# Kernel optimization log

Measured on AMD Instinct MI355X. Metric: run time of the kernel, lower is better.

Reference implementation:

```python
import math
import jax
import jax.numpy as jnp
from jax import lax
import numpy as np

D_MODEL = 1024
BATCH = 32
SEQ = 256
DEPTH = 4
DEC_BATCH = 2
DEC_SEQ = 2048
PAST_LEN = 512

GRID_W = 64
N_MIXERS = 3
D_INNER = 2 * D_MODEL
N_S5_LAYERS = (DEPTH + 2) // 3
N_POOL_LAYERS = (DEPTH + 1) // 3
N_MLA_LAYERS = DEPTH // 3
S5_GROUP = 16
S5_GROUPS = D_INNER // S5_GROUP
S5_STATE = 64
POOL_WINDOWS = (2, 4, 8, 16)
POOL_GROUPS = len(POOL_WINDOWS)
POOL_GROUP_W = D_INNER // POOL_GROUPS
MLA_HEADS = 16
MLA_NOPE = 128
MLA_ROPE = 64
MLA_V = 128
MLA_Q_RANK = 256
MLA_KV_RANK = 128
ROPE_THETA = 10000.0
ATTN_BLOCK = 128
NORM_EPS = 1e-6


def _f32(t):
    return t.astype(jnp.float32)


def _rmsnorm(x, g):
    xf = _f32(x)
    y = xf * lax.rsqrt(jnp.mean(xf * xf, axis=-1, keepdims=True) + NORM_EPS)
    return (y * _f32(g)).astype(x.dtype)


def _ada(cond, w, b):
    m = jax.nn.silu(cond) @ w + b
    return jnp.split(m, 3, axis=-1)


def _lin_rec(left, right):
    a_l, b_l = left
    a_r, b_r = right
    return a_r * a_l, a_r * b_l + b_r


def _s5_mixer(h, h0_re, h0_im, w_in, lam_re, lam_im, log_step, b_re, b_im, c_re, c_im,
              d_skip, glu_w, glu_b, w_out):
    bsz, n_tok, _ = h.shape
    u, z = jnp.split(h @ w_in, 2, axis=-1)
    uf = _f32(u)
    ug = uf.reshape(bsz, n_tok, S5_GROUPS, S5_GROUP).astype(jnp.complex64)
    y = _f32(d_skip) * uf
    fin_re, fin_im = [], []
    for dirn in range(2):
        lam = lax.complex(_f32(lam_re[dirn]), _f32(lam_im[dirn]))
        step = jnp.exp(_f32(log_step[dirn]))[:, None]
        lam_bar = jnp.exp(lam * step)
        b_bar = ((lam_bar - 1.0) / lam)[..., None] * lax.complex(_f32(b_re[dirn]), _f32(b_im[dirn]))
        c_mat = lax.complex(_f32(c_re[dirn]), _f32(c_im[dirn]))
        bu = jnp.einsum('blgc,gpc->blgp', ug, b_bar)
        h0 = lax.complex(_f32(h0_re[:, dirn]), _f32(h0_im[:, dirn]))
        edge = 0 if dirn == 0 else n_tok - 1
        bu = bu.at[:, edge].add(lam_bar * h0)
        a = jnp.broadcast_to(lam_bar, (1, n_tok) + lam_bar.shape)
        _, states = lax.associative_scan(_lin_rec, (a, bu), axis=1, reverse=(dirn == 1))
        y = y + jnp.einsum('blgp,gcp->blgc', states, c_mat).real.reshape(bsz, n_tok, D_INNER)
        final = states[:, n_tok - 1 - edge]
        fin_re.append(final.real)
        fin_im.append(final.imag)
    y = jax.nn.gelu(y)
    y = y * jax.nn.sigmoid(y @ _f32(glu_w) + _f32(glu_b))
    out = (y.astype(h.dtype) * jax.nn.silu(z)) @ w_out
    return out, jnp.stack(fin_re, axis=1), jnp.stack(fin_im, axis=1)


def _pool_mixer(h, w_in, pool_w, pool_scale, w_out):
    bsz, n_tok, _ = h.shape
    u, z = jnp.split(h @ w_in, 2, axis=-1)
    ug = _f32(u).reshape(bsz, n_tok, POOL_GROUPS, POOL_GROUP_W)
    cs = jnp.concatenate([jnp.zeros_like(ug[:, :1]), jnp.cumsum(ug, axis=1)], axis=1)
    t = np.arange(n_tok)
    pooled = []
    for g, win in enumerate(POOL_WINDOWS):
        lo = win // 2
        start = np.clip(t - lo, 0, n_tok)
        end = np.clip(t - lo + win, 0, n_tok)
        cnt = (end - start).astype(np.float32)[:, None]
        csg = cs[:, :, g]
        pooled.append((csg[:, end] - csg[:, start]) / cnt - ug[:, :, g])
    p = jnp.stack(pooled, axis=2)
    m = jnp.einsum('blgc,gcd->blgd', p, _f32(pool_w)).reshape(bsz, n_tok, D_INNER)
    m = m * _f32(pool_scale)
    return (m.astype(h.dtype) * jax.nn.silu(z)) @ w_out


def _rope_2d(x, n_tok):
    rows = n_tok // GRID_W
    tok = jnp.arange(rows * GRID_W)
    row = (tok // GRID_W).astype(jnp.float32)
    col = (tok % GRID_W).astype(jnp.float32)
    axis_dim = MLA_ROPE // 2
    half = axis_dim // 2
    inv = ROPE_THETA ** (-jnp.arange(half, dtype=jnp.float32) / half)
    bshape = (n_tok,) + (1,) * (x.ndim - 3) + (half,)
    xf = _f32(x)
    out = []
    for i, pos in enumerate((row, col)):
        ang = (pos[:, None] * inv).reshape(bshape)
        cos, sin = jnp.cos(ang), jnp.sin(ang)
        seg = xf[..., i * axis_dim:(i + 1) * axis_dim]
        x1, x2 = seg[..., :half], seg[..., half:]
        out += [x1 * cos - x2 * sin, x1 * sin + x2 * cos]
    return jnp.concatenate(out, axis=-1).astype(x.dtype)


def _mla_project(h, w_in, q_norm, wq_b, kv_norm):
    bsz, n_tok, _ = h.shape
    splits = [MLA_Q_RANK, MLA_Q_RANK + MLA_KV_RANK, MLA_Q_RANK + MLA_KV_RANK + MLA_ROPE]
    q_a, ckv, kpe, z = jnp.split(h @ w_in, splits, axis=-1)
    q = (_rmsnorm(q_a, q_norm) @ wq_b).reshape(bsz, n_tok, MLA_HEADS, MLA_NOPE + MLA_ROPE)
    return q[..., :MLA_NOPE], q[..., MLA_NOPE:], _rmsnorm(ckv, kv_norm), kpe, z


def _mla_expand(ckv_n, wkv_b):
    bsz, n_tok, _ = ckv_n.shape
    kv = (ckv_n @ wkv_b).reshape(bsz, n_tok, MLA_HEADS, MLA_NOPE + MLA_V)
    return kv[..., :MLA_NOPE], kv[..., MLA_NOPE:]


def _mla_attend(q_nope, q_pe, k_nope, k_pe, v):
    bsz, n_q, n_h, _ = q_nope.shape
    qb = math.gcd(n_q, ATTN_BLOCK)
    nb = n_q // qb
    scale = (MLA_NOPE + MLA_ROPE) ** -0.5

    def to_blocks(t):
        return t.reshape((bsz, nb, qb) + t.shape[2:]).swapaxes(0, 1)

    def block(qs):
        qn, qp = qs
        s = jnp.einsum('bqhd,bkhd->bhqk', qn, k_nope) + jnp.einsum('bqhr,bkr->bhqk', qp, k_pe)
        p = jax.nn.softmax(_f32(s) * scale, axis=-1)
        return jnp.einsum('bhqk,bkhd->bqhd', p.astype(v.dtype), v)

    o = lax.map(block, (to_blocks(q_nope), to_blocks(q_pe)))
    return o.swapaxes(0, 1).reshape(bsz, n_q, n_h * MLA_V)


def _mla_context(h, w_in, q_norm, wq_b, kv_norm, wkv_b, w_out):
    q_nope, q_pe, ckv_n, kpe, z = _mla_project(h, w_in, q_norm, wq_b, kv_norm)
    k_nope, v = _mla_expand(ckv_n, wkv_b)
    o = _mla_attend(q_nope, q_pe, k_nope, kpe, v)
    return (o * jax.nn.silu(z)) @ w_out, ckv_n, kpe


def _mla_latent(h, ctx_ckv, ctx_kpe, w_in, q_norm, wq_b, kv_norm, wkv_b, w_out):
    n_tok = h.shape[1]
    q_nope, q_pe, ckv_n, kpe, z = _mla_project(h, w_in, q_norm, wq_b, kv_norm)
    q_pe = _rope_2d(q_pe, n_tok)
    kpe = _rope_2d(kpe, n_tok)
    k_nope, v = _mla_expand(jnp.concatenate([ctx_ckv.astype(ckv_n.dtype), ckv_n], axis=1), wkv_b)
    k_pe = jnp.concatenate([ctx_kpe.astype(kpe.dtype), kpe], axis=1)
    o = _mla_attend(q_nope, q_pe, k_nope, k_pe, v)
    return (o * jax.nn.silu(z)) @ w_out


def setup_inputs(seed: int = 0) -> dict:
    key = jax.random.key(seed)
    ks = iter(jax.random.split(key, 48))

    def nrm(shape, scale=1.0):
        return scale * jax.random.normal(next(ks), shape, jnp.float32)

    def gain(shape):
        return 1.0 + nrm(shape, 0.02)

    G, P, W, D = S5_GROUPS, S5_STATE, D_INNER, D_MODEL
    s5_lam_im = jnp.pi * jnp.arange(P, dtype=jnp.float32) + nrm((N_S5_LAYERS, 2, G, P), 0.01)
    s5_log_step = jax.random.uniform(next(ks), (N_S5_LAYERS, 2, G), jnp.float32,
                                     math.log(1e-3), math.log(1e-1))
    mla_in = MLA_Q_RANK + MLA_KV_RANK + MLA_ROPE + W
    return {
        'x_prompt': nrm((BATCH, SEQ, D)),
        'x_sample': nrm((DEC_BATCH, DEC_SEQ, D)),
        'state_s5_re': nrm((DEC_BATCH, N_S5_LAYERS, 2, G, P), 0.1),
        'state_s5_im': nrm((DEC_BATCH, N_S5_LAYERS, 2, G, P), 0.1),
        'cache_ckv': nrm((DEC_BATCH, N_MLA_LAYERS, PAST_LEN, MLA_KV_RANK)),
        'cache_kpe': nrm((DEC_BATCH, N_MLA_LAYERS, PAST_LEN, MLA_ROPE)),
        'c': nrm((DEC_BATCH, D)),
        'c_ctx': nrm((D,)),
        'norm_g': gain((DEPTH, D)),
        'ada_w': nrm((DEPTH, D, 3 * D), 0.5 * D ** -0.5),
        'ada_b': nrm((DEPTH, 3 * D), 0.02),
        'final_norm_g': gain((D,)),
        's5_w_in': nrm((N_S5_LAYERS, D, 2 * W), D ** -0.5),
        's5_lam_re': -0.5 + nrm((N_S5_LAYERS, 2, G, P), 0.01),
        's5_lam_im': s5_lam_im,
        's5_log_step': s5_log_step,
        's5_b_re': nrm((N_S5_LAYERS, 2, G, P, S5_GROUP), (2 * S5_GROUP) ** -0.5),
        's5_b_im': nrm((N_S5_LAYERS, 2, G, P, S5_GROUP), (2 * S5_GROUP) ** -0.5),
        's5_c_re': nrm((N_S5_LAYERS, 2, G, S5_GROUP, P), (2 * P) ** -0.5),
        's5_c_im': nrm((N_S5_LAYERS, 2, G, S5_GROUP, P), (2 * P) ** -0.5),
        's5_d': nrm((N_S5_LAYERS, W)),
        's5_glu_w': nrm((N_S5_LAYERS, W, W), W ** -0.5),
        's5_glu_b': nrm((N_S5_LAYERS, W), 0.02),
        's5_w_out': nrm((N_S5_LAYERS, W, D), W ** -0.5),
        'pool_w_in': nrm((N_POOL_LAYERS, D, 2 * W), D ** -0.5),
        'pool_w': nrm((N_POOL_LAYERS, POOL_GROUPS, POOL_GROUP_W, POOL_GROUP_W), POOL_GROUP_W ** -0.5),
        'pool_scale': 1.0 + nrm((N_POOL_LAYERS, W), 0.1),
        'pool_w_out': nrm((N_POOL_LAYERS, W, D), W ** -0.5),
        'mla_w_in': nrm((N_MLA_LAYERS, D, mla_in), D ** -0.5),
        'mla_q_norm': gain((N_MLA_LAYERS, MLA_Q_RANK)),
        'mla_wq_b': nrm((N_MLA_LAYERS, MLA_Q_RANK, MLA_HEADS * (MLA_NOPE + MLA_ROPE)), MLA_Q_RANK ** -0.5),
        'mla_kv_norm': gain((N_MLA_LAYERS, MLA_KV_RANK)),
        'mla_wkv_b': nrm((N_MLA_LAYERS, MLA_KV_RANK, MLA_HEADS * (MLA_NOPE + MLA_V)), MLA_KV_RANK ** -0.5),
        'mla_w_out': nrm((N_MLA_LAYERS, MLA_HEADS * MLA_V, D), (MLA_HEADS * MLA_V) ** -0.5),
    }


def reference(x_prompt, x_sample, state_s5_re, state_s5_im, cache_ckv, cache_kpe, c, c_ctx,
              norm_g, ada_w, ada_b, final_norm_g,
              s5_w_in, s5_lam_re, s5_lam_im, s5_log_step, s5_b_re, s5_b_im, s5_c_re, s5_c_im,
              s5_d, s5_glu_w, s5_glu_b, s5_w_out,
              pool_w_in, pool_w, pool_scale, pool_w_out,
              mla_w_in, mla_q_norm, mla_wq_b, mla_kv_norm, mla_wkv_b, mla_w_out):
    xp, xs = x_prompt, x_sample
    zero_state = jnp.zeros((xp.shape[0], 2, S5_GROUPS, S5_STATE), jnp.float32)
    new_re, new_im, new_ckv, new_kpe = [], [], [], []
    for layer in range(DEPTH):
        kind = layer % N_MIXERS
        j = layer // N_MIXERS
        sh_p, sc_p, g_p = _ada(c_ctx, ada_w[layer], ada_b[layer])
        sh_s, sc_s, g_s = [t[:, None] for t in _ada(c, ada_w[layer], ada_b[layer])]
        hp = _rmsnorm(xp, norm_g[layer]) * (1 + sc_p) + sh_p
        hs = _rmsnorm(xs, norm_g[layer]) * (1 + sc_s) + sh_s
        if kind == 0:
            prm = (s5_w_in[j], s5_lam_re[j], s5_lam_im[j], s5_log_step[j], s5_b_re[j], s5_b_im[j],
                   s5_c_re[j], s5_c_im[j], s5_d[j], s5_glu_w[j], s5_glu_b[j], s5_w_out[j])
            yp, fin_re, fin_im = _s5_mixer(hp, zero_state, zero_state, *prm)
            ys, _, _ = _s5_mixer(hs, state_s5_re[:, j], state_s5_im[:, j], *prm)
            new_re.append(fin_re)
            new_im.append(fin_im)
        elif kind == 1:
            prm = (pool_w_in[j], pool_w[j], pool_scale[j], pool_w_out[j])
            yp = _pool_mixer(hp, *prm)
            ys = _pool_mixer(hs, *prm)
# ... rest of the reference not shown
```

## Files before the change

### kernel.hip

```cpp
#include <hip/hip_runtime.h>
#include <hip/hip_cooperative_groups.h>
#include <cstdio>
namespace cg = cooperative_groups;

#ifndef MK_SINGLE
#define MK_SINGLE 1
#endif

typedef unsigned short u16;
using bf16x8 = __attribute__((ext_vector_type(8))) short;
using f32x4  = __attribute__((ext_vector_type(4))) float;
using u16x4  = __attribute__((ext_vector_type(4))) unsigned short;
using u16x8  = __attribute__((ext_vector_type(8))) unsigned short;

struct Params {
  const float *x_prompt, *x_sample, *st_re, *st_im, *cache_ckv, *cache_kpe, *c, *c_ctx;
  const float *norm_g, *ada_w, *ada_b, *final_g;
  const float *s5_w_in, *s5_lam_re, *s5_lam_im, *s5_log_step, *s5_b_re, *s5_b_im, *s5_c_re, *s5_c_im;
  const float *s5_d, *s5_glu_w, *s5_glu_b, *s5_w_out;
  const float *pool_w_in, *pool_w, *pool_scale, *pool_w_out;
  const float *mla_w_in, *mla_q_norm, *mla_wq_b, *mla_kv_norm, *mla_wkv_b, *mla_w_out;
  float* out;
  char* ws;
};

constexpr size_t MiB = 1ull << 20;
constexpr size_t OFF_W = 0, OFF_A = 20 * MiB, OFF_B = 116 * MiB, OFF_C = 164 * MiB, OFF_M = 212 * MiB,
                 OFF_H = 228 * MiB;
constexpr size_t OFF_BAR = OFF_M + 512 * 1024;
constexpr size_t OFF_MOD = OFF_M, OFF_QAN = OFF_M + 1 * MiB, OFF_KB = OFF_M + 7 * MiB, OFF_VT = OFF_M + 12 * MiB;
constexpr size_t W_WIN = OFF_W, W_GLU = OFF_W + 8 * MiB, W_POOLW = OFF_W + 8 * MiB, W_WQ = OFF_W + 6 * MiB,
                 W_WUV = OFF_W + 8 * MiB, W_WOUT = OFF_W + 16 * MiB;
constexpr size_t A_QA = OFF_A + 72 * MiB, A_CKVF = OFF_A + 84 * MiB, A_KPEF = OFF_A + 90 * MiB;
constexpr size_t B_WST = OFF_B, B_WBIG = OFF_B + 16 * MiB;

constexpr int OUT_RE = 12582912, OUT_IM = 13631488, OUT_CKV = 14680064, OUT_KPE = 15728640;

#define NT_TOK 12288
#define LDS_BYTES 147456

__device__ __forceinline__ u16 f2bf(float f) {
  unsigned u = __float_as_uint(f);
  u += 0x7fffu + ((u >> 16) & 1u);
  return (u16)(u >> 16);
}
__device__ __forceinline__ float bf2f(u16 h) { return __uint_as_float(((unsigned)h) << 16); }
__device__ __forceinline__ float fsigmoid(float x) { return 1.f / (1.f + __expf(-x)); }
__device__ __forceinline__ float fsilu(float x) { return x * fsigmoid(x); }
__device__ __forceinline__ float fgelu(float x) {
  float y = 0.7978845608028654f * (x + 0.044715f * x * x * x);
  float t = 1.f - 2.f / (__expf(2.f * y) + 1.f);
  return 0.5f * x * (1.f + t);
}
__device__ __forceinline__ float2 cis_rev(double rev) {
  double f = rev - rint(rev);
  float ff = (float)f;
  return make_float2(__builtin_amdgcn_cosf(ff), __builtin_amdgcn_sinf(ff));
}
__device__ __forceinline__ float wave_sum(float v) {
#pragma unroll
  for (int o = 32; o > 0; o >>= 1) v += __shfl_xor(v, o);
  return v;
}
__device__ __forceinline__ int cond_of_row(int row) { return row < 8192 ? 0 : 1 + ((row - 8192) >> 11); }
__device__ __forceinline__ u16x4 pack4(f32x4 v) {
  u16x4 r;
  r[0] = f2bf(v[0]); r[1] = f2bf(v[1]); r[2] = f2bf(v[2]); r[3] = f2bf(v[3]);
  return r;
}

__device__ __forceinline__ size_t blkA(int row, int k, int KT) { return ((size_t)((row >> 8) * KT + (k >> 6)) * 256 + (row & 255)) * 64 + (k & 63); }
__device__ __forceinline__ size_t blkB(int n, int k, int KT) { return ((size_t)((n >> 7) * KT + (k >> 6)) * 128 + (n & 127)) * 64 + (k & 63); }
__device__ __forceinline__ size_t ugaddr(int tok, int ch) { return ((size_t)((ch >> 4) * 768 + (tok >> 4))) * 256 + (tok & 15) * 16 + (ch & 15); }
__device__ __forceinline__ size_t xaddr(int row, int g, int col) { return ((((size_t)g * 6 + (row >> 7)) * 4 + (col >> 6)) * 128 + (row & 127)) * 64 + (col & 63); }

#define WAIT_VM(n) asm volatile("s_waitcnt vmcnt(" #n ")" ::: "memory")
#define BARRIER()                        \
  do {                                   \
    asm volatile("" ::: "memory");       \
    __builtin_amdgcn_s_barrier();        \
    asm volatile("" ::: "memory");       \
  } while (0)

__device__ __forceinline__ void glds16(const void* g, char* l) {
  __builtin_amdgcn_global_load_lds((const unsigned*)g, (unsigned*)l, 16, 0, 0);
}

template <int WM, int WN, bool LINA, bool LINB, int MI = 4, class AF, class BF>
__device__ __forceinline__ void gemm_loop(char* lds, int nk, AF af, BF bf, f32x4 (&acc)[MI][4], int ksa = 64, int ksb = 64) {
  constexpr int BM = WM * MI * 16, BN = WN * 64;
  constexpr int NA = BM / 64, NB = BN / 64, NG = NA + NB;
  constexpr int STG = (BM + BN) * 128;
  static_assert(3 * STG <= LDS_BYTES, "lds");
  static_assert(NG <= 2 * MI, "glds slots");
  const int tid = threadIdx.x, lane = tid & 63, wid = tid >> 6;
  const int wr = wid / WN, wc = wid % WN, fr = lane & 15, fq = lane >> 4;
  const int srow = tid >> 3;
  const int skc = ((tid & 7) ^ (srow & 7)) * 8;
#pragma unroll
  for (int mi = 0; mi < MI; ++mi)
#pragma unroll
// ... 54 lines not shown
      if (g < H1) { if (pf) glds_one(g, kt + 2, nbase); }
      __builtin_amdgcn_sched_barrier(0);
    }
    asm volatile("s_waitcnt lgkmcnt(0)" ::: "memory");
    if (pf) { asm volatile("s_waitcnt vmcnt(%0)" ::"n"(H1) : "memory"); } else { WAIT_VM(0); }
    BARRIER();
    if (kt + 1 < nk) {
      const char* na = lds + nxt * STG + rowoffA;
      const char* nbp = lds + nxt * STG + rowoffB;
#pragma unroll
      for (int m2 = 0; m2 < MI; ++m2) a0[m2] = *(const bf16x8*)(na + m2 * 2048 + off0);
#pragma unroll
      for (int n2 = 0; n2 < 4; ++n2) b0[n2] = *(const bf16x8*)(nbp + n2 * 2048 + off0);
    }
    __builtin_amdgcn_sched_barrier(0);
#pragma unroll
    for (int g = 0; g < MI; ++g) {
#pragma unroll
      for (int ni = 0; ni < 4; ++ni)
        acc[g][ni] = __builtin_amdgcn_mfma_f32_16x16x32_bf16(b1[ni], a1[g], acc[g][ni], 0, 0, 0);
      __builtin_amdgcn_sched_barrier(0);
      if (H1 + g < NG) { if (pf) glds_one(H1 + g, kt + 2, nbase); }
      __builtin_amdgcn_sched_barrier(0);
    }
    cur = nxt;
  }
}

template <int MI, class AF, class BF>
__device__ __forceinline__ void gemm_loop2(char* lds, int nk, AF af, BF bf, f32x4 (&acc)[MI][4], int ksa, int ksb) {
  constexpr int BM = 2 * MI * 16, BN = 256;
  constexpr int NA = BM / 64, NB = BN / 64, NG = NA + NB;
  constexpr int STG = (BM + BN) * 128;
  static_assert(2 * STG <= LDS_BYTES, "lds");
  static_assert(NG <= 2 * MI, "glds slots");
  const int tid = threadIdx.x, lane = tid & 63, wid = tid >> 6;
  const int wr = wid >> 2, wc = wid & 3, fr = lane & 15, fq = lane >> 4;
  const int srow = tid >> 3;
  const int skc = ((tid & 7) ^ (srow & 7)) * 8;
#pragma unroll
  for (int mi = 0; mi < MI; ++mi)
#pragma unroll
    for (int ni = 0; ni < 4; ++ni) acc[mi][ni] = f32x4{0.f, 0.f, 0.f, 0.f};
  const u16* pa[NA];
  const u16* pb[NB];
#pragma unroll
  for (int i = 0; i < NA; ++i) pa[i] = af(srow + i * 64, skc);
#pragma unroll
  for (int i = 0; i < NB; ++i) pb[i] = bf(srow + i * 64, skc);
  auto glds_one = [&](int i, int kt, char* base) {
    if (i < NA) glds16(pa[i] + kt * ksa, base + i * 8192);
    else glds16(pb[i - NA] + kt * ksb, base + BM * 128 + (i - NA) * 8192);
  };
  {
    char* base = lds + tid * 16;
#pragma unroll
    for (int i = 0; i < NG; ++i) glds_one(i, 0, base);
  }
  const int rowoffA = (wr * (MI * 16) + fr) * 128, rowoffB = BM * 128 + (wc * 64 + fr) * 128;
  for (int kt = 0; kt < nk; ++kt) {
    const int cur = kt & 1;
    WAIT_VM(0);
    BARRIER();
    const bool pf = kt + 1 < nk;
    char* nbase = lds + (cur ^ 1) * STG + tid * 16;
    const char* sa = lds + cur * STG + rowoffA;
    const char* sb = lds + cur * STG + rowoffB;
#pragma unroll
    for (int ks = 0; ks < 2; ++ks) {
      const int off = ((ks * 4 + fq) ^ (fr & 7)) << 4;
      bf16x8 a[MI], b[4];
#pragma unroll
      for (int mi = 0; mi < MI; ++mi) a[mi] = *(const bf16x8*)(sa + mi * 2048 + off);
#pragma unroll
      for (int ni = 0; ni < 4; ++ni) b[ni] = *(const bf16x8*)(sb + ni * 2048 + off);
      __builtin_amdgcn_sched_barrier(0);
#pragma unroll
      for (int g = 0; g < MI; ++g) {
#pragma unroll
        for (int ni = 0; ni < 4; ++ni)
          acc[g][ni] = __builtin_amdgcn_mfma_f32_16x16x32_bf16(b[ni], a[g], acc[g][ni], 0, 0, 0);
        __builtin_amdgcn_sched_barrier(0);
        if (ks * MI + g < NG) { if (pf) glds_one(ks * MI + g, kt + 1, nbase); }
        __builtin_amdgcn_sched_barrier(0);
      }
    }
  }
  BARRIER();
}

#define EPI2_LOOP(MI_)                                                           \
  const int _lane = threadIdx.x & 63, _wid = threadIdx.x >> 6;                   \
  const int _wr = _wid >> 2, _wc = _wid & 3, _fr = _lane & 15, _fq = _lane >> 4; \
  _Pragma("unroll") for (int mi = 0; mi < (MI_); ++mi) _Pragma("unroll") for (int ni = 0; ni < 4; ++ni)
#define EPI2_ROW(m0, MI_) ((m0) + _wr * ((MI_) * 16) + mi * 16 + _fr)
#define EPI2_COL(n0) ((n0) + _wc * 64 + ni * 16 + _fq * 4)

#define EPI_LOOP(WM_, WN_)                                                       \
  const int _lane = threadIdx.x & 63, _wid = threadIdx.x >> 6;                   \
  const int _wr = _wid / (WN_), _wc = _wid % (WN_), _fr = _lane & 15, _fq = _lane >> 4; \
  _Pragma("unroll") for (int mi = 0; mi < 4; ++mi) _Pragma("unroll") for (int ni = 0; ni < 4; ++ni)
#define EPI_ROW(m0) ((m0) + _wr * 64 + mi * 16 + _fr)
#define EPI_COL(n0) ((n0) + _wc * 64 + ni * 16 + _fq * 4)

__device__ __forceinline__ void ada_item(const Params& p, int item, char* lds) {
  const int tid = threadIdx.x;
  const int layer = item / 48, n0 = (item % 48) * 64;
  float* sc = (float*)lds;
  float* red = sc + 3072;
  for (int i = tid; i < 3072; i += 512) {
    int cond = i >> 10, k = i & 1023;
    float v = cond == 0 ? p.c_ctx[k] : p.c[(cond - 1) * 1024 + k];
    sc[i] = fsilu(v);
  }
  __syncthreads();
  const int cq = tid & 15, kg = tid >> 4;
// ... 17 lines not shown
#pragma unroll
    for (int e = 0; e < 4; ++e) red[(kg * 3 + c) * 64 + cq * 4 + e] = a[c][e];
  __syncthreads();
  if (tid < 192) {
    int cond = tid >> 6, nn = tid & 63;
    float sum = 0.f;
#pragma unroll 8
    for (int g = 0; g < 32; ++g) sum += red[(g * 3 + cond) * 64 + nn];
    sum += p.ada_b[layer * 3072 + n0 + nn];
    ((float*)(p.ws + OFF_MOD))[(layer * 3 + cond) * 3072 + n0 + nn] = sum;
  }
  __syncthreads();
}

template <int KR>
__device__ __forceinline__ void conv_tile(const float* src, int ld, int k0, int n0, u16* dst, int ldd, int drow0, char* lds, int blkKT = 0) {
  float* t = (float*)lds;
  const int tid = threadIdx.x;
  float4 v[KR / 32];
#pragma unroll
  for (int i = 0; i < KR / 32; ++i) {
    int kk = (tid >> 4) + i * 32, n4 = (tid & 15) * 4;
    v[i] = *(const float4*)(src + (size_t)(k0 + kk) * ld + n0 + n4);
  }
#pragma unroll
  for (int i = 0; i < KR / 32; ++i) {
    int kk = (tid >> 4) + i * 32, n4 = (tid & 15) * 4;
    t[kk * 65 + n4 + 0] = v[i].x; t[kk * 65 + n4 + 1] = v[i].y; t[kk * 65 + n4 + 2] = v[i].z; t[kk * 65 + n4 + 3] = v[i].w;
  }
  __syncthreads();
#pragma unroll
  for (int r = 0; r < KR / 64; ++r) {
    int i = tid >> 3, kc = (tid & 7) * 8 + r * 64;
    u16x8 o;
#pragma unroll
    for (int q = 0; q < 8; ++q) o[q] = f2bf(t[(kc + q) * 65 + i]);
    if (blkKT) {
      const int n = drow0 + i;
      *(u16x8*)(dst + ((size_t)((n >> 7) * blkKT + ((k0 + kc) >> 6)) * 128 + (n & 127)) * 64 + (kc & 63)) = o;
    } else {
      *(u16x8*)(dst + (size_t)(drow0 + i) * ldd + k0 + kc) = o;
    }
  }
  __syncthreads();
}

__device__ __forceinline__ void conv_item(const Params& p, int layer, int it, char* lds) {
  const int kind = layer % 3, j = layer / 3;
  if (kind == 0) {
    if (it < 256) {
      int kt = it >> 6, nt = it & 63;
      conv_tile<256>(p.s5_w_in + (size_t)j * 1024 * 4096, 4096, kt * 256, nt * 64, (u16*)(p.ws + W_WIN), 1024, nt * 64, lds, 16);
    } else if (it < 512) {
      int t = it - 256, kt = t >> 5, nt = t & 31;
      conv_tile<256>(p.s5_glu_w + (size_t)j * 2048 * 2048, 2048, kt * 256, nt * 64, (u16*)(p.ws + W_GLU), 2048, nt * 64, lds, 32);
    } else {
      int t = it - 512, kt = t >> 4, nt = t & 15;
      conv_tile<256>(p.s5_w_out + (size_t)j * 2048 * 1024, 1024, kt * 256, nt * 64, (u16*)(p.ws + W_WOUT), 2048, nt * 64, lds, 32);
    }
  } else if (kind == 1) {
    if (it < 256) {
      int kt = it >> 6, nt = it & 63;
      conv_tile<256>(p.pool_w_in + (size_t)j * 1024 * 4096, 4096, kt * 256, nt * 64, (u16*)(p.ws + W_WIN), 1024, nt * 64, lds, 16);
    } else if (it < 320) {
      int t = it - 256, g = t >> 4, r = t & 15, kt = r >> 3, nt = r & 7;
      conv_tile<256>(p.pool_w + ((size_t)j * 4 + g) * 512 * 512, 512, kt * 256, nt * 64, (u16*)(p.ws + W_POOLW), 512,
                g * 512 + nt * 64, lds, 8);
    } else {
      int t = it - 320, kt = t >> 4, nt = t & 15;
// ... 26 lines not shown
  return p.out + (size_t)row * 1024;
}

__device__ __forceinline__ void norm_item(const Params& p, int layer, int item, char* lds) {
  const int tid = threadIdx.x, lane = tid & 63, wid = tid >> 6;
  float* ma = (float*)lds;
  float* mb = ma + 1024;
  const int row0 = item * 32;
  const int cond = cond_of_row(row0);
  const float* mod = (const float*)(p.ws + OFF_MOD) + (size_t)(layer * 3 + cond) * 3072;
  for (int i = tid; i < 1024; i += 512) {
    ma[i] = p.norm_g[layer * 1024 + i] * (1.f + mod[1024 + i]);
    mb[i] = mod[i];
  }
  __syncthreads();
  u16* h = (u16*)(p.ws + OFF_H);
#pragma unroll 1
  for (int i = 0; i < 4; ++i) {
    const int row = row0 + wid * 4 + i;
    const float* x = x_row(p, layer, row);
    float4 v[4];
    float ss = 0.f;
#pragma unroll
    for (int q = 0; q < 4; ++q) {
      v[q] = *(const float4*)(x + q * 256 + lane * 4);
      ss += v[q].x * v[q].x + v[q].y * v[q].y + v[q].z * v[q].z + v[q].w * v[q].w;
    }
    ss = wave_sum(ss);
    const float rstd = rsqrtf(ss * (1.f / 1024.f) + 1e-6f);
#pragma unroll
    for (int q = 0; q < 4; ++q) {
      const int c = q * 256 + lane * 4;
      float4 a = *(const float4*)(ma + c), b = *(const float4*)(mb + c);
      u16x4 o;
      o[0] = f2bf(v[q].x * rstd * a.x + b.x);
      o[1] = f2bf(v[q].y * rstd * a.y + b.y);
      o[2] = f2bf(v[q].z * rstd * a.z + b.z);
      o[3] = f2bf(v[q].w * rstd * a.w + b.w);
      *(u16x4*)(h + ((size_t)((row >> 8) * 16 + (c >> 6)) * 256 + (row & 255)) * 64 + (c & 63)) = o;
    }
  }
  __syncthreads();
}

__device__ __forceinline__ void derive_item(const Params& p, int j, int g, char* lds) {
  const int tid = threadIdx.x;
  float2* pw = (float2*)lds;
  float2* bb = pw + 2 * 17 * 64;
  float2* cc = bb + 2 * 64 * 16;
  float* kt = (float*)(cc + 2 * 16 * 64);
  for (int i = tid; i < 2 * 17 * 64; i += 512) {
    int pp = i & 63, k = (i >> 6) % 17, dir = i / (17 * 64);
    int li = ((j * 2 + dir) * 128 + g) * 64 + pp;
    float lr = p.s5_lam_re[li], lim = p.s5_lam_im[li];
    float st = __expf(p.s5_log_step[(j * 2 + dir) * 128 + g]);
    float mag = __expf((float)k * lr * st);
    float2 cs = cis_rev((double)k * (double)lim * (double)st * 0.15915494309189535);
    pw[i] = make_float2(mag * cs.x, mag * cs.y);
  }
  for (int i = tid; i < 2 * 16 * 64; i += 512) {
    int pp = i & 63, c = (i >> 6) & 15, dir = i >> 10;
    size_t ci = ((size_t)((j * 2 + dir) * 128 + g) * 16 + c) * 64 + pp;
    cc[i] = make_float2(p.s5_c_re[ci], p.s5_c_im[ci]);
  }
  __syncthreads();
  for (int i = tid; i < 2 * 64 * 16; i += 512) {
    int c = i & 15, pp = (i >> 4) & 63, dir = i >> 10;
    int li = ((j * 2 + dir) * 128 + g) * 64 + pp;
    float lr = p.s5_lam_re[li], lim = p.s5_lam_im[li];
    float2 lb = pw[(dir * 17 + 1) * 64 + pp];
    float nr = lb.x - 1.f, ni = lb.y;
    float den = 1.f / (lr * lr + lim * lim);
    float cr = (nr * lr + ni * lim) * den, ci = (ni * lr - nr * lim) * den;
    size_t bi = ((size_t)li) * 16 + c;
    float br = p.s5_b_re[bi], bim = p.s5_b_im[bi];
    bb[i] = make_float2(cr * br - ci * bim, cr * bim + ci * br);
  }
  __syncthreads();
  for (int o = tid; o < 8192; o += 512) {
    int c2 = o & 15, c = (o >> 4) & 15, lag = (o >> 8) & 15, dir = o >> 12;
    float acc = 0.f;
    for (int pp = 0; pp < 64; ++pp) {
      float2 C = cc[(dir * 16 + c) * 64 + pp], P = pw[(dir * 17 + lag) * 64 + pp], B = bb[(dir * 64 + pp) * 16 + c2];
      float cpx = C.x * P.x - C.y * P.y, cpy = C.x * P.y + C.y * P.x;
      acc += cpx * B.x - cpy * B.y;
    }
    kt[o] = acc;
  }
  __syncthreads();
  u16* wbig = (u16*)(p.ws + B_WBIG) + (size_t)g * 256 * 512;
  for (int q = tid; q < 256 * 64; q += 512) {
    int o = q >> 6, k0 = (q & 63) * 8;
    int t = o >> 4, c = o & 15;
    u16x8 v;
    if (k0 < 256) {
      int s = k0 >> 4, c20 = k0 & 15;
      float dsk = p.s5_d[j * 2048 + g * 16 + c];
#pragma unroll
      for (int e = 0; e < 8; ++e) {
        int c2 = c20 + e;
        float val = 0.f;
        if (s <= t) val += kt[((0 * 16 + (t - s)) * 16 + c) * 16 + c2];
        if (s >= t) val += kt[((1 * 16 + (s - t)) * 16 + c) * 16 + c2];
        if (s == t && c2 == c) val += dsk;
        v[e] = f2bf(val);
      }
    } else {
      int dir = k0 >= 384 ? 1 : 0;
      int kk = k0 - 256 - dir * 128;
      int ri = kk >> 6, p0 = kk & 63;
      int e_pow = dir == 0 ? t + 1 : 16 - t;
#pragma unroll
      for (int e = 0; e < 8; ++e) {
        int pp = p0 + e;
        float2 C = cc[(dir * 16 + c) * 64 + pp], P = pw[(dir * 17 + e_pow) * 64 + pp];
        float val = ri == 0 ? (C.x * P.x - C.y * P.y) : -(C.x * P.y + C.y * P.x);
        v[e] = f2bf(val);
      }
    }
    *(u16x8*)(wbig + blkB(o, k0, 8)) = v;
  }
  u16* wst = (u16*)(p.ws + B_WST) + (size_t)g * 256 * 256;
  for (int q = tid; q < 256 * 32; q += 512) {
    int o = q >> 5, k0 = (q & 31) * 8;
    int dir = o >> 7, ri = (o >> 6) & 1, pp = o & 63;
    int s = k0 >> 4, c20 = k0 & 15;
    int e_pow = dir == 0 ? 15 - s : s;
    float2 P = pw[(dir * 17 + e_pow) * 64 + pp];
    u16x8 v;
#pragma unroll
    for (int e = 0; e < 8; ++e) {
      float2 B = bb[(dir * 64 + pp) * 16 + c20 + e];
      float val = ri == 0 ? (P.x * B.x - P.y * B.y) : (P.x * B.y + P.y * B.x);
      v[e] = f2bf(val);
    }
    *(u16x8*)(wst + blkB(o, k0, 4)) = v;
  }
  __syncthreads();
}

__device__ __forceinline__ void wqabs_item(const Params& p, int item, char* lds) {
  const int tid = threadIdx.x;
  const int h = item >> 3, l0 = (item & 7) * 16;
  float* bs = (float*)lds;
  {
    int li = tid >> 5, d4 = (tid & 31) * 4;
    *(float4*)(bs + li * 128 + d4) = *(const float4*)(p.mla_wkv_b + (size_t)(l0 + li) * 4096 + h * 256 + d4);
  }
  __syncthreads();
  const int r = tid & 255, lh = tid >> 8;
  float acc[8];
#pragma unroll
  for (int i = 0; i < 8; ++i) acc[i] = 0.f;
  const float* arow = p.mla_wq_b + (size_t)r * 3072 + h * 192;
  for (int d4 = 0; d4 < 32; ++d4) {
    float4 a = *(const float4*)(arow + d4 * 4);
#pragma unroll
    for (int i = 0; i < 8; ++i) {
      float4 b = *(const float4*)(bs + (lh * 8 + i) * 128 + d4 * 4);
      acc[i] += a.x * b.x + a.y * b.y + a.z * b.z + a.w * b.w;
    }
  }
  u16* wq = (u16*)(p.ws + W_WQ);
#pragma unroll
  for (int i = 0; i < 8; ++i) wq[blkB(h * 192 + l0 + lh * 8 + i, r, 4)] = f2bf(acc[i]);
  __syncthreads();
}

__device__ __forceinline__ void ph_prep(const Params& p, int layer, bool with_ada, bool with_norm, char* lds, int bid, int nb) {
  const int kind = layer % 3, j = layer / 3;
  const int n_special = (kind == 0 || kind == 2) ? 128 : 0;
  const int n_ada = with_ada ? 192 : 0;
  const int n_conv = conv_count(layer);
  const int n_norm = with_norm ? 384 : 0;
  const int total = n_special + n_ada + n_conv + n_norm;
  for (int it = bid; it < total; it += nb) {
    int t = it;
    if (t < n_special) {
      if (kind == 0) derive_item(p, j, t, lds); else wqabs_item(p, t, lds);
      continue;
    }
    t -= n_special;
    if (t < n_ada) { ada_item(p, t, lds); continue; }
    t -= n_ada;
    if (t < n_norm) { norm_item(p, layer, t, lds); continue; }
    t -= n_norm;
    conv_item(p, layer, t, lds);
  }
}
__device__ __forceinline__ void ph_norm(const Params& p, int layer, char* lds, int bid, int nb) {
  for (int it = bid; it < 384; it += nb) norm_item(p, layer, it, lds);
}

__device__ __forceinline__ void tile_mn(int t, int MT, int NT, int& mt, int& nt) {
  int per = 8 * NT;
  int grp = t / per, r = t % per;
  int gm = MT - grp * 8; gm = gm > 8 ? 8 : gm;
  mt = grp * 8 + r % gm; nt = r / gm;
}

__device__ __forceinline__ void ph_inproj(const Params& p, char* lds, int bid, int nb) {
  const u16* h = (const u16*)(p.ws + OFF_H);
  const u16* w = (const u16*)(p.ws + W_WIN);
  u16* uz = (u16*)(p.ws + OFF_A);
// ... 213 lines not shown

__device__ __forceinline__ void ph_poolmm(const Params& p, int j, char* lds, int bid, int nb) {
  const u16* pb = (const u16*)(p.ws + OFF_B);
  const u16* w = (const u16*)(p.ws + W_POOLW);
  const u16* uz = (const u16*)(p.ws + OFF_A);
  u16* m = (u16*)(p.ws + OFF_C);
  for (int l = (bid >> 3); l < 48 * 2; l += (nb >> 3)) {
    const int mt = l / 2, nt = (bid & 7) * 2 + l % 2;
    const int m0 = mt * 256, n0 = nt * 128, gi = n0 >> 9;
    f32x4 acc[4][4];
    gemm_loop<4, 2, true, true>(lds, 8,
        [&](int r, int k) { return pb + ((size_t)(mt * 32 + gi * 8) * 256 + r) * 64 + k; },
        [&](int r, int k) { return w + ((size_t)(nt * 8) * 128 + r) * 64 + k; }, acc, 256 * 64, 128 * 64);
    EPI_LOOP(4, 2) {
      const int row = EPI_ROW(m0), col = EPI_COL(n0);
      f32x4 v = acc[mi][ni];
      float4 sc = *(const float4*)(p.pool_scale + j * 2048 + col);
      u16x4 zv = *(const u16x4*)(uz + (size_t)NT_TOK * 2048 + (size_t)row * 2048 + col);
      f32x4 o;
      o[0] = v[0] * sc.x * bf2f(zv[0]); o[1] = v[1] * sc.y * bf2f(zv[1]);
      o[2] = v[2] * sc.z * bf2f(zv[2]); o[3] = v[3] * sc.w * bf2f(zv[3]);
      *(u16x4*)(m + blkA(row, col, 32)) = pack4(o);
    }
  }
}

__device__ __forceinline__ void ph_inproj_mla(const Params& p, char* lds, int bid, int nb) {
  const u16* h = (const u16*)(p.ws + OFF_H);
  const u16* w = (const u16*)(p.ws + W_WIN);
  float* qa = (float*)(p.ws + A_QA);
  float* ckvf = (float*)(p.ws + A_CKVF);
  float* kpef = (float*)(p.ws + A_KPEF);
  u16* zb = (u16*)(p.ws + OFF_B);
  for (int t = bid; t < 48 * 20; t += nb) {
    int mt, nt; tile_mn(t, 48, 20, mt, nt);
    const int m0 = mt * 256, n0 = nt * 128;
    f32x4 acc[4][4];
    gemm_loop<4, 2, true, true>(lds, 16,
        [&](int r, int k) { return h + ((size_t)(mt * 16) * 256 + r) * 64 + k; },
        [&](int r, int k) { int n = n0 + r; n = n > 2495 ? 2495 : n; return w + ((size_t)((n >> 7) * 16) * 128 + (n & 127)) * 64 + k; }, acc, 256 * 64, 128 * 64);
    EPI_LOOP(4, 2) {
      const int row = EPI_ROW(m0), col = EPI_COL(n0);
      f32x4 v = acc[mi][ni];
      if (col < 256) {
        *(f32x4*)(qa + (size_t)row * 256 + col) = v;
      } else if (col < 384) {
        *(f32x4*)(ckvf + (size_t)row * 128 + (col - 256)) = v;
      } else if (col < 448) {
        *(f32x4*)(kpef + (size_t)row * 64 + (col - 384)) = v;
      } else if (col < 2496) {
        v[0] = fsilu(v[0]); v[1] = fsilu(v[1]); v[2] = fsilu(v[2]); v[3] = fsilu(v[3]);
        *(u16x4*)(zb + (size_t)row * 2048 + (col - 448)) = pack4(v);
      }
    }
  }
}

__device__ __forceinline__ int vt_slot(int pos) {
  int k = pos & 31;
  return (pos & ~31) | (((k >> 2) & 3) * 8 + (k >> 4) * 4 + (k & 3));
}

__device__ __forceinline__ void ph_mlanorm(const Params& p, int j, char* lds, int bid, int nb) {
  const int tid = threadIdx.x, lane = tid & 63, wid = tid >> 6;
  const float* qa = (const float*)(p.ws + A_QA);
  const float* ckvf = (const float*)(p.ws + A_CKVF);
  const float* kpef = (const float*)(p.ws + A_KPEF);
  u16* qan = (u16*)(p.ws + OFF_QAN);
  u16* Kb = (u16*)(p.ws + OFF_KB);
  u16* VT = (u16*)(p.ws + OFF_VT);
  u16* tile = (u16*)lds;
  for (int it = bid; it < 208; it += nb) {
    const bool cache = it >= 192;
    int kvrow0, pos0, Lk; size_t vtbase;
    int tok0 = 0, cb = 0, ci0 = 0;
// ... 195 lines not shown
        if (ks < 5) {
          __builtin_amdgcn_sched_barrier(0);
          if (pfn) glds_kv(ks, kt + 1, cur ^ 1);
          __builtin_amdgcn_sched_barrier(0);
        }
      }
      bf16x8 pf[2][2];
#pragma unroll
      for (int qs = 0; qs < 2; ++qs) {
        float mx = s[0][qs][0];
#pragma unroll
        for (int sub = 0; sub < 4; ++sub)
#pragma unroll
          for (int jj = 0; jj < 4; ++jj) mx = fmaxf(mx, s[sub][qs][jj]);
        mx = fmaxf(mx, __shfl_xor(mx, 16));
        mx = fmaxf(mx, __shfl_xor(mx, 32));
        const float mnew = fmaxf(mrun[qs], mx);
        const float alpha = __builtin_amdgcn_exp2f(mrun[qs] - mnew);
        mrun[qs] = mnew;
        float ps = 0.f;
#pragma unroll
        for (int sub = 0; sub < 4; ++sub)
#pragma unroll
          for (int jj = 0; jj < 4; ++jj) {
            float e = __builtin_amdgcn_exp2f(s[sub][qs][jj] - mnew);
            s[sub][qs][jj] = e;
            ps += e;
          }
        lrun[qs] = lrun[qs] * alpha + ps;
#pragma unroll
        for (int d = 0; d < 8; ++d) { O[d][qs][0] *= alpha; O[d][qs][1] *= alpha; O[d][qs][2] *= alpha; O[d][qs][3] *= alpha; }
#pragma unroll
        for (int kbk = 0; kbk < 2; ++kbk) {
          bf16x8 f;
#pragma unroll
          for (int jj = 0; jj < 4; ++jj) {
            f[jj] = (short)f2bf(s[kbk * 2][qs][jj]);
            f[4 + jj] = (short)f2bf(s[kbk * 2 + 1][qs][jj]);
          }
          pf[kbk][qs] = f;
        }
      }
#pragma unroll
      for (int d = 0; d < 8; ++d)
#pragma unroll
        for (int kbk = 0; kbk < 2; ++kbk) {
          bf16x8 vf = *(const bf16x8*)(vb + (d * 16 + fr) * 128 + (((kbk * 4 + fq) ^ (fr & 7)) << 4));
          O[d][0] = __builtin_amdgcn_mfma_f32_16x16x32_bf16(vf, pf[kbk][0], O[d][0], 0, 0, 0);
          O[d][1] = __builtin_amdgcn_mfma_f32_16x16x32_bf16(vf, pf[kbk][1], O[d][1], 0, 0, 0);
        }
    }
    BARRIER();
#pragma unroll
    for (int qs = 0; qs < 2; ++qs) {
      float l = lrun[qs];
      l += __shfl_xor(l, 16);
      l += __shfl_xor(l, 32);
      const float il = 1.f / l;
      const int tok = tokq0 + wid * 32 + qs * 16 + fr;
#pragma unroll
      for (int d = 0; d < 8; ++d) {
        f32x4 o = O[d][qs];
        o[0] *= il; o[1] *= il; o[2] *= il; o[3] *= il;
        *(u16x4*)(ol + blkA(tok, h * 128 + d * 16 + fq * 4, 32)) = pack4(o);
      }
    }
  }
}

__device__ __forceinline__ void ph_oexp(const Params& p, char* lds, int bid, int nb) {
  const u16* ol = (const u16*)(p.ws + OFF_C);
  const u16* w = (const u16*)(p.ws + W_WUV);
  const u16* zb = (const u16*)(p.ws + OFF_B);
// ... 145 lines not shown
}

template <int PH>
__device__ __forceinline__ void run_all(const Params& p, char* lds, cg::grid_group& grid, const XcdBarrier& xb, int bid, int nb) {
  if constexpr (PH < N_PHASES) {
    run_phase<PH>(p, lds, bid, nb);
#ifdef DUP_PHASE
    if constexpr (PH == DUP_PHASE) { xcd_barrier(xb); run_phase<PH>(p, lds, bid, nb); }
#endif
    if constexpr (PH + 1 < N_PHASES) {
      if constexpr (PH == 0) grid.sync(); else xcd_barrier(xb);
      run_all<PH + 1>(p, lds, grid, xb, bid, nb);
    }
  }
}

#if MK_SINGLE
__global__ void __launch_bounds__(512) k_mega(Params p) {
  __shared__ __attribute__((aligned(16))) char lds[LDS_BYTES];
  __shared__ uint4 xb_words;
  __shared__ int s_vbid;
  cg::grid_group grid = cg::this_grid();
  unsigned* bar = (unsigned*)(p.ws + OFF_BAR);
  if (threadIdx.x == 0) {
    xb_words = make_uint4(0u, 0u, 0u, 0u);
    const unsigned x = xb_xcc_id() & 7u;
    const unsigned j = atomicAdd(&bar[XCD_BAR_WORDS + 64 * x], 1u);
    s_vbid = (int)(j * 8u + x);
  }
  __syncthreads();
  XcdBarrier xb = xcd_barrier_post(bar, (volatile LAS unsigned*)&xb_words);
  const int nb = gridDim.x;
  run_phase<0>(p, lds, blockIdx.x, nb);
  grid.sync();
  int vb = s_vbid;
  {
    bool ok = (nb & 7) == 0;
#pragma unroll
    for (int x = 0; x < 8; ++x) ok = ok && (xb_ld(&bar[XCD_BAR_WORDS + 64 * x]) == (unsigned)(nb >> 3));
    if (!ok) vb = blockIdx.x;
  }
  run_all<1>(p, lds, grid, xb, vb, nb);
}
#else
template <int PH>
__global__ void __launch_bounds__(512) __attribute__((amdgpu_waves_per_eu(2, 2))) k_phase(Params p) {
  __shared__ __attribute__((aligned(16))) char lds[LDS_BYTES];
  run_phase<PH>(p, lds, blockIdx.x, gridDim.x);
}
template <int PH>
static void launch_all(const Params& p, hipStream_t stream) {
  if constexpr (PH < N_PHASES) {
    k_phase<PH><<<256, 512, 0, stream>>>(p);
    launch_all<PH + 1>(p, stream);
  }
}
#endif

extern "C" void kernel_launch(void* const* d_in, const int* in_sizes, int n_in, void* d_out, int out_size,
                              void* d_ws, size_t ws_size, hipStream_t stream) {
  Params p{};
  const float** f = (const float**)&p;
  for (int i = 0; i < 34; ++i) f[i] = (const float*)d_in[i];
  p.out = (float*)d_out;
  p.ws = (char*)d_ws;
#if MK_SINGLE
  static int grid_blocks = 0;
// ... 18 lines not shown
```

Measured before the change: 2.230 ms.

## Use packed bf16 conversion, split S5 derive work, retile MLA input GEMM, add prefetch

Replaces the manual round-to-nearest bf16 conversion with a packed two-wide hardware conversion, used across many epilogues and the attention P packing. The S5 kernel-weight derivation is split into four quarter items per group, giving the prep phase more parallel work. The MLA input projection moves to the 256x256 gemm_loop2 tiling with an XCD-aware tile order. gemm_loop2 gains a dummy global_load_lds prefetch two k-steps ahead and relaxes its vmcnt wait. The first grid.sync is replaced by the custom XCD barrier.

```diff
diff --git a/kernel.hip b/kernel.hip
--- a/kernel.hip
+++ b/kernel.hip
@@ -39,11 +39,16 @@
 #define NT_TOK 12288
 #define LDS_BYTES 147456
 
-__device__ __forceinline__ u16 f2bf(float f) {
-  unsigned u = __float_as_uint(f);
-  u += 0x7fffu + ((u >> 16) & 1u);
-  return (u16)(u >> 16);
-}
+typedef float f32x2_t __attribute__((ext_vector_type(2)));
+typedef __bf16 bf16x2_t __attribute__((ext_vector_type(2)));
+typedef unsigned u32x2_t __attribute__((ext_vector_type(2)));
+typedef unsigned u32x4_t __attribute__((ext_vector_type(4)));
+__device__ __forceinline__ unsigned pack2bf(float a, float b) {
+  f32x2_t v = {a, b};
+  bf16x2_t r = __builtin_convertvector(v, bf16x2_t);
+  return __builtin_bit_cast(unsigned, r);
+}
+__device__ __forceinline__ u16 f2bf(float f) { return (u16)(pack2bf(f, 0.f) & 0xffffu); }
 __device__ __forceinline__ float bf2f(u16 h) { return __uint_as_float(((unsigned)h) << 16); }
 __device__ __forceinline__ float fsigmoid(float x) { return 1.f / (1.f + __expf(-x)); }
 __device__ __forceinline__ float fsilu(float x) { return x * fsigmoid(x); }
@@ -64,9 +69,12 @@
 }
 __device__ __forceinline__ int cond_of_row(int row) { return row < 8192 ? 0 : 1 + ((row - 8192) >> 11); }
 __device__ __forceinline__ u16x4 pack4(f32x4 v) {
-  u16x4 r;
-  r[0] = f2bf(v[0]); r[1] = f2bf(v[1]); r[2] = f2bf(v[2]); r[3] = f2bf(v[3]);
-  return r;
+  u32x2_t w = {pack2bf(v[0], v[1]), pack2bf(v[2], v[3])};
+  return __builtin_bit_cast(u16x4, w);
+}
+__device__ __forceinline__ u16x8 pack8(const float* a) {
+  u32x4_t w = {pack2bf(a[0], a[1]), pack2bf(a[2], a[3]), pack2bf(a[4], a[5]), pack2bf(a[6], a[7])};
+  return __builtin_bit_cast(u16x8, w);
 }
 
 __device__ __forceinline__ size_t blkA(int row, int k, int KT) { return ((size_t)((row >> 8) * KT + (k >> 6)) * 256 + (row & 255)) * 64 + (k & 63); }
@@ -187,8 +195,8 @@
   constexpr int BM = 2 * MI * 16, BN = 256;
   constexpr int NA = BM / 64, NB = BN / 64, NG = NA + NB;
   constexpr int STG = (BM + BN) * 128;
-  static_assert(2 * STG <= LDS_BYTES, "lds");
-  static_assert(NG <= 2 * MI, "glds slots");
+  static_assert(2 * STG + 2048 <= LDS_BYTES, "lds");
+  static_assert(NG < 2 * MI, "glds slots");
   const int tid = threadIdx.x, lane = tid & 63, wid = tid >> 6;
   const int wr = wid >> 2, wc = wid & 3, fr = lane & 15, fq = lane >> 4;
   const int srow = tid >> 3;
@@ -207,15 +215,24 @@
     if (i < NA) glds16(pa[i] + kt * ksa, base + i * 8192);
     else glds16(pb[i - NA] + kt * ksb, base + BM * 128 + (i - NA) * 8192);
   };
+  const int pidx = tid < BM + BN ? tid : BM + BN - 1;
+  const u16* ppf = pidx < BM ? af(pidx, 0) : bf(pidx - BM, 0);
+  const int pstride = pidx < BM ? ksa : ksb;
+  char* pdummy = lds + 2 * STG + tid * 4;
+  auto prefetch = [&](int kt) {
+    const int k2 = kt < nk ? kt : nk - 1;
+    __builtin_amdgcn_global_load_lds((const unsigned*)(ppf + (size_t)k2 * pstride), (unsigned*)pdummy, 4, 0, 0);
+  };
   {
     char* base = lds + tid * 16;
 #pragma unroll
     for (int i = 0; i < NG; ++i) glds_one(i, 0, base);
+    prefetch(2);
   }
   const int rowoffA = (wr * (MI * 16) + fr) * 128, rowoffB = BM * 128 + (wc * 64 + fr) * 128;
   for (int kt = 0; kt < nk; ++kt) {
     const int cur = kt & 1;
-    WAIT_VM(0);
+    WAIT_VM(1);
     BARRIER();
     const bool pf = kt + 1 < nk;
     char* nbase = lds + (cur ^ 1) * STG + tid * 16;
@@ -237,6 +254,7 @@
           acc[g][ni] = __builtin_amdgcn_mfma_f32_16x16x32_bf16(b[ni], a[g], acc[g][ni], 0, 0, 0);
         __builtin_amdgcn_sched_barrier(0);
         if (ks * MI + g < NG) { if (pf) glds_one(ks * MI + g, kt + 1, nbase); }
+        if (ks * MI + g == NG) prefetch(kt + 3);
         __builtin_amdgcn_sched_barrier(0);
       }
     }
@@ -320,9 +338,10 @@
 #pragma unroll
   for (int r = 0; r < KR / 64; ++r) {
     int i = tid >> 3, kc = (tid & 7) * 8 + r * 64;
-    u16x8 o;
-#pragma unroll
-    for (int q = 0; q < 8; ++q) o[q] = f2bf(t[(kc + q) * 65 + i]);
+    float tv[8];
+#pragma unroll
+    for (int q = 0; q < 8; ++q) tv[q] = t[(kc + q) * 65 + i];
+    u16x8 o = pack8(tv);
     if (blkKT) {
       const int n = drow0 + i;
       *(u16x8*)(dst + ((size_t)((n >> 7) * blkKT + ((k0 + kc) >> 6)) * 128 + (n & 127)) * 64 + (kc & 63)) = o;
@@ -415,19 +434,17 @@
     for (int q = 0; q < 4; ++q) {
       const int c = q * 256 + lane * 4;
       float4 a = *(const float4*)(ma + c), b = *(const float4*)(mb + c);
-      u16x4 o;
-      o[0] = f2bf(v[q].x * rstd * a.x + b.x);
-      o[1] = f2bf(v[q].y * rstd * a.y + b.y);
-      o[2] = f2bf(v[q].z * rstd * a.z + b.z);
-      o[3] = f2bf(v[q].w * rstd * a.w + b.w);
+      f32x4 ov = {v[q].x * rstd * a.x + b.x, v[q].y * rstd * a.y + b.y, v[q].z * rstd * a.z + b.z, v[q].w * rstd * a.w + b.w};
+      u16x4 o = pack4(ov);
       *(u16x4*)(h + ((size_t)((row >> 8) * 16 + (c >> 6)) * 256 + (row & 255)) * 64 + (c & 63)) = o;
     }
   }
   __syncthreads();
 }
 
-__device__ __forceinline__ void derive_item(const Params& p, int j, int g, char* lds) {
+__device__ __forceinline__ void derive_item(const Params& p, int j, int item, char* lds) {
   const int tid = threadIdx.x;
+  const int g = item >> 2, qu = item & 3;
   float2* pw = (float2*)lds;
   float2* bb = pw + 2 * 17 * 64;
   float2* cc = bb + 2 * 64 * 16;
@@ -460,8 +477,9 @@
     bb[i] = make_float2(cr * br - ci * bim, cr * bim + ci * br);
   }
   __syncthreads();
-  for (int o = tid; o < 8192; o += 512) {
-    int c2 = o & 15, c = (o >> 4) & 15, lag = (o >> 8) & 15, dir = o >> 12;
+  for (int o = tid; o < 2048; o += 512) {
+    int c2 = o & 15, cq = (o >> 4) & 3, lag = (o >> 6) & 15, dir = o >> 10;
+    int c = qu * 4 + cq;
     float acc = 0.f;
     for (int pp = 0; pp < 64; ++pp) {
       float2 C = cc[(dir * 16 + c) * 64 + pp], P = pw[(dir * 17 + lag) * 64 + pp], B = bb[(dir * 64 + pp) * 16 + c2];
@@ -472,10 +490,10 @@
   }
   __syncthreads();
   u16* wbig = (u16*)(p.ws + B_WBIG) + (size_t)g * 256 * 512;
-  for (int q = tid; q < 256 * 64; q += 512) {
-    int o = q >> 6, k0 = (q & 63) * 8;
-    int t = o >> 4, c = o & 15;
-    u16x8 v;
+  for (int q = tid; q < 64 * 64; q += 512) {
+    int rowi = q >> 6, k0 = (q & 63) * 8;
+    int t = rowi >> 2, cq = rowi & 3, c = qu * 4 + cq, o = t * 16 + c;
+    float tv[8];
     if (k0 < 256) {
       int s = k0 >> 4, c20 = k0 & 15;
       float dsk = p.s5_d[j * 2048 + g * 16 + c];
@@ -483,10 +501,10 @@
       for (int e = 0; e < 8; ++e) {
         int c2 = c20 + e;
         float val = 0.f;
-        if (s <= t) val += kt[((0 * 16 + (t - s)) * 16 + c) * 16 + c2];
-        if (s >= t) val += kt[((1 * 16 + (s - t)) * 16 + c) * 16 + c2];
+        if (s <= t) val += kt[((0 * 16 + (t - s)) * 4 + cq) * 16 + c2];
+        if (s >= t) val += kt[((1 * 16 + (s - t)) * 4 + cq) * 16 + c2];
         if (s == t && c2 == c) val += dsk;
-        v[e] = f2bf(val);
+        tv[e] = val;
       }
     } else {
       int dir = k0 >= 384 ? 1 : 0;
@@ -497,27 +515,26 @@
       for (int e = 0; e < 8; ++e) {
         int pp = p0 + e;
         float2 C = cc[(dir * 16 + c) * 64 + pp], P = pw[(dir * 17 + e_pow) * 64 + pp];
-        float val = ri == 0 ? (C.x * P.x - C.y * P.y) : -(C.x * P.y + C.y * P.x);
-        v[e] = f2bf(val);
-      }
-    }
-    *(u16x8*)(wbig + blkB(o, k0, 8)) = v;
+        tv[e] = ri == 0 ? (C.x * P.x - C.y * P.y) : -(C.x * P.y + C.y * P.x);
+      }
+    }
+    *(u16x8*)(wbig + blkB(o, k0, 8)) = pack8(tv);
   }
   u16* wst = (u16*)(p.ws + B_WST) + (size_t)g * 256 * 256;
-  for (int q = tid; q < 256 * 32; q += 512) {
-    int o = q >> 5, k0 = (q & 31) * 8;
-    int dir = o >> 7, ri = (o >> 6) & 1, pp = o & 63;
+  for (int q = tid; q < 64 * 32; q += 512) {
+    int rowi = q >> 5, k0 = (q & 31) * 8;
+    int dir = rowi >> 5, ri = (rowi >> 4) & 1, pp = qu * 16 + (rowi & 15);
+    int o = dir * 128 + ri * 64 + pp;
     int s = k0 >> 4, c20 = k0 & 15;
     int e_pow = dir == 0 ? 15 - s : s;
     float2 P = pw[(dir * 17 + e_pow) * 64 + pp];
-    u16x8 v;
+    float tv[8];
 #pragma unroll
     for (int e = 0; e < 8; ++e) {
       float2 B = bb[(dir * 64 + pp) * 16 + c20 + e];
-      float val = ri == 0 ? (P.x * B.x - P.y * B.y) : (P.x * B.y + P.y * B.x);
-      v[e] = f2bf(val);
-    }
-    *(u16x8*)(wst + blkB(o, k0, 4)) = v;
+      tv[e] = ri == 0 ? (P.x * B.x - P.y * B.y) : (P.x * B.y + P.y * B.x);
+    }
+    *(u16x8*)(wst + blkB(o, k0, 4)) = pack8(tv);
   }
   __syncthreads();
 }
@@ -552,7 +569,7 @@
 
 __device__ __forceinline__ void ph_prep(const Params& p, int layer, bool with_ada, bool with_norm, char* lds, int bid, int nb) {
   const int kind = layer % 3, j = layer / 3;
-  const int n_special = (kind == 0 || kind == 2) ? 128 : 0;
+  const int n_special = kind == 0 ? 512 : (kind == 2 ? 128 : 0);
   const int n_ada = with_ada ? 192 : 0;
   const int n_conv = conv_count(layer);
   const int n_norm = with_norm ? 384 : 0;
@@ -832,15 +849,16 @@
   float* ckvf = (float*)(p.ws + A_CKVF);
   float* kpef = (float*)(p.ws + A_KPEF);
   u16* zb = (u16*)(p.ws + OFF_B);
-  for (int t = bid; t < 48 * 20; t += nb) {
-    int mt, nt; tile_mn(t, 48, 20, mt, nt);
-    const int m0 = mt * 256, n0 = nt * 128;
-    f32x4 acc[4][4];
-    gemm_loop<4, 2, true, true>(lds, 16,
-        [&](int r, int k) { return h + ((size_t)(mt * 16) * 256 + r) * 64 + k; },
-        [&](int r, int k) { int n = n0 + r; n = n > 2495 ? 2495 : n; return w + ((size_t)((n >> 7) * 16) * 128 + (n & 127)) * 64 + k; }, acc, 256 * 64, 128 * 64);
-    EPI_LOOP(4, 2) {
-      const int row = EPI_ROW(m0), col = EPI_COL(n0);
+  for (int t = bid; t < 480; t += nb) {
+    const int x = t & 7, l = t >> 3;
+    const int mt = x * 6 + l / 10, nt = l % 10;
+    const int m0 = mt * 256, n0 = nt * 256;
+    f32x4 acc[8][4];
+    gemm_loop2<8>(lds, 16,
+        [&](int r, int k) { return h + blkA(m0 + r, k, 16); },
+        [&](int r, int k) { int n = n0 + r; n = n > 2495 ? 2495 : n; return w + blkB(n, k, 16); }, acc, 256 * 64, 128 * 64);
+    EPI2_LOOP(8) {
+      const int row = EPI2_ROW(m0, 8), col = EPI2_COL(n0);
       f32x4 v = acc[mi][ni];
       if (col < 256) {
         *(f32x4*)(qa + (size_t)row * 256 + col) = v;
@@ -1102,13 +1120,9 @@
         for (int d = 0; d < 8; ++d) { O[d][qs][0] *= alpha; O[d][qs][1] *= alpha; O[d][qs][2] *= alpha; O[d][qs][3] *= alpha; }
 #pragma unroll
         for (int kbk = 0; kbk < 2; ++kbk) {
-          bf16x8 f;
-#pragma unroll
-          for (int jj = 0; jj < 4; ++jj) {
-            f[jj] = (short)f2bf(s[kbk * 2][qs][jj]);
-            f[4 + jj] = (short)f2bf(s[kbk * 2 + 1][qs][jj]);
-          }
-          pf[kbk][qs] = f;
+          u32x4_t w = {pack2bf(s[kbk * 2][qs][0], s[kbk * 2][qs][1]), pack2bf(s[kbk * 2][qs][2], s[kbk * 2][qs][3]),
+                       pack2bf(s[kbk * 2 + 1][qs][0], s[kbk * 2 + 1][qs][1]), pack2bf(s[kbk * 2 + 1][qs][2], s[kbk * 2 + 1][qs][3])};
+          pf[kbk][qs] = __builtin_bit_cast(bf16x8, w);
         }
       }
 #pragma unroll
@@ -1320,7 +1334,7 @@
   XcdBarrier xb = xcd_barrier_post(bar, (volatile LAS unsigned*)&xb_words);
   const int nb = gridDim.x;
   run_phase<0>(p, lds, blockIdx.x, nb);
-  grid.sync();
+  xcd_barrier(xb);
   int vb = s_vbid;
   {
     bool ok = (nb & 7) == 0;
```

Result: faster. 2.086 ms (-6.5%).
